# Performance work log

Measured on AMD Instinct MI355X. Metric: run time of the kernel, lower is better.

Reference implementation:

```python
"""Hybrid decoder block with parallel head groups (Hymba-style integration).

One layer, over all SEQ positions at once:
  h = x + 1/2 * SwiGLU_1(RMSNorm(h))                        (macaron half-step FFN, before mixing)
  u = RMSNorm(h); proj = u @ W_in                           (one combined input projection)
     columns -> [HGRN2 group: q | f | i | g] [short-conv group: B | C | v]
     HGRN2 group : 8 heads x 128, gated linear recurrence with state expansion, chunkwise, causal
     conv group  : y = B * conv_w3(C * v), depthwise causal width-3 convolution, 8 channel groups
  h = h + W_out(concat(groupnorm outputs))                  (one output projection)
  h = h + 1/2 * SwiGLU_2(RMSNorm(h))                        (macaron half-step FFN, after mixing)
  h = h + sigmoid(RMSNorm(h) @ W_pg) * (p[i] @ W_pe)        (per-layer input embedding)
  y = RMSNorm_final(h)
Inputs : x (BATCH, SEQ, D_MODEL), p (DEPTH, BATCH, SEQ, 256), parameters stacked over DEPTH.
Output : (BATCH, SEQ, D_MODEL).
"""
import jax, jax.numpy as jnp
from jax import lax

D_MODEL = 2048
BATCH = 4
SEQ = 2048
DEPTH = 1

PLE_DIM = 256
MIX_W = D_MODEL
HGRN_W = MIX_W // 2
CONV_W = MIX_W - HGRN_W
HGRN_HEAD_DIM = 128
HGRN_HEADS = HGRN_W // HGRN_HEAD_DIM
HGRN_CHUNK = 64
CONV_K = 3
CONV_GROUPS = 8
D_FF = 5632
EPS = 1e-6
MIX_IN = 4 * HGRN_W + 3 * CONV_W
SPLITS = [HGRN_W, 2 * HGRN_W, 3 * HGRN_W, 4 * HGRN_W,
          4 * HGRN_W + CONV_W, 4 * HGRN_W + 2 * CONV_W]


def rms_norm(x, g):
    xf = x.astype(jnp.float32)
    r = lax.rsqrt(jnp.mean(xf * xf, axis=-1, keepdims=True) + EPS)
    return (xf * r).astype(x.dtype) * g


def swiglu(x, w_gate, w_up, w_down):
    return (jax.nn.silu(x @ w_gate) * (x @ w_up)) @ w_down


def hgrn2_chunked(q, f_logit, v, lb):
    """HGRN2 recurrence. q, f_logit, v: (B, S, H, Dh); lb: (H, Dh) lower bound.
    f_t = lb + (1-lb) sigmoid(f_logit_t); k_t = 1 - f_t
    S_t = diag(f_t) S_{t-1} + k_t outer v_t ;  o_t = S_t^T silu(q_t)
    Chunkwise: intra-chunk masked pairwise decays, inter-chunk state carried by scan."""
    bsz, s, h, dh = q.shape
    nc = s // HGRN_CHUNK
    qf = jax.nn.silu(q.astype(jnp.float32))
    f = lb + (1.0 - lb) * jax.nn.sigmoid(f_logit.astype(jnp.float32))
    k = 1.0 - f
    log_f = jnp.log(f)
    vf = v.astype(jnp.float32)

    def to_chunks(a):
        return a.reshape(bsz, nc, HGRN_CHUNK, h, dh).transpose(1, 0, 3, 2, 4)

    qc, kc, vc, lc = to_chunks(qf), to_chunks(k), to_chunks(vf), to_chunks(log_f)
    bc = jnp.cumsum(lc, axis=-2)
    causal = jnp.tril(jnp.ones((HGRN_CHUNK, HGRN_CHUNK), dtype=bool))

    def step(state, xs):
        qx, kx, vx, bx = xs
        rel = bx[..., :, None, :] - bx[..., None, :, :]
        decay = jnp.exp(jnp.where(causal[:, :, None], rel, -jnp.inf))
        scores = jnp.einsum('bhtk,bhsk,bhtsk->bhts', qx, kx, decay)
        o = (jnp.einsum('bhts,bhsv->bhtv', scores, vx)
             + jnp.einsum('bhtk,bhkv->bhtv', qx * jnp.exp(bx), state))
        b_last = bx[..., -1:, :]
        state = (jnp.exp(b_last)[..., 0, :, None] * state
                 + jnp.einsum('bhsk,bhsv->bhkv', kx * jnp.exp(b_last - bx), vx))
        return state, o

    s0 = jnp.zeros((bsz, h, dh, dh), jnp.float32)
    _, o = lax.scan(step, s0, (qc, kc, vc, bc))
    return o.transpose(1, 0, 3, 2, 4).reshape(bsz, s, h, dh).astype(q.dtype)


def short_conv(b_gate, c_gate, v, w_conv):
    """y_t = B_t * sum_j w[j] * (C*v)_{t-2+j}, causal depthwise width-3. Inputs (B,S,Cw), w_conv (3,Cw)."""
    u = c_gate * v
    up = jnp.pad(u, ((0, 0), (CONV_K - 1, 0), (0, 0)))
    s = u.shape[1]
    y = w_conv[0] * up[:, 0:s] + w_conv[1] * up[:, 1:s + 1] + w_conv[2] * up[:, 2:s + 2]
    return b_gate * y


def setup_inputs(seed: int = 0) -> dict:
    key = jax.random.key(seed)
    ks = jax.random.split(key, 24)

    def w(k, shape, fan_in):
        return jax.random.normal(k, shape, jnp.float32) * (fan_in ** -0.5)

    def gain(k, shape):
        return 1.0 + 0.02 * jax.random.normal(k, shape, jnp.float32)

    return {
        "x": jax.random.normal(ks[0], (BATCH, SEQ, D_MODEL), jnp.float32),
        "p": jax.random.normal(ks[1], (DEPTH, BATCH, SEQ, PLE_DIM), jnp.float32),
        "norm_ffn1": gain(ks[2], (DEPTH, D_MODEL)),
        "ffn1_gate": w(ks[3], (DEPTH, D_MODEL, D_FF), D_MODEL),
        "ffn1_up": w(ks[4], (DEPTH, D_MODEL, D_FF), D_MODEL),
        "ffn1_down": w(ks[5], (DEPTH, D_FF, D_MODEL), D_FF),
        "norm_mix": gain(ks[6], (DEPTH, D_MODEL)),
        "w_in": w(ks[7], (DEPTH, D_MODEL, MIX_IN), D_MODEL),
        "conv_w": w(ks[8], (DEPTH, CONV_K, CONV_W), CONV_K),
        "hgrn_lb_logits": jax.random.normal(ks[9], (DEPTH + 1, HGRN_W), jnp.float32),
        "hgrn_norm": gain(ks[10], (DEPTH, HGRN_HEAD_DIM)),
        "conv_norm": gain(ks[11], (DEPTH, CONV_W)),
        "w_out": w(ks[12], (DEPTH, MIX_W, D_MODEL), MIX_W),
        "norm_ffn2": gain(ks[13], (DEPTH, D_MODEL)),
        "ffn2_gate": w(ks[14], (DEPTH, D_MODEL, D_FF), D_MODEL),
        "ffn2_up": w(ks[15], (DEPTH, D_MODEL, D_FF), D_MODEL),
        "ffn2_down": w(ks[16], (DEPTH, D_FF, D_MODEL), D_FF),
        "norm_ple": gain(ks[17], (DEPTH, D_MODEL)),
        "w_ple": w(ks[18], (DEPTH, PLE_DIM, D_MODEL), PLE_DIM),
        "w_ple_gate": w(ks[19], (DEPTH, D_MODEL, D_MODEL), D_MODEL),
        "norm_final": gain(ks[20], (D_MODEL,)),
    }


def reference(x, p, norm_ffn1, ffn1_gate, ffn1_up, ffn1_down, norm_mix, w_in, conv_w,
              hgrn_lb_logits, hgrn_norm, conv_norm, w_out, norm_ffn2, ffn2_gate, ffn2_up,
              ffn2_down, norm_ple, w_ple, w_ple_gate, norm_final):
    bsz, s, _ = x.shape
    lb_all = jnp.cumsum(jax.nn.softmax(hgrn_lb_logits.astype(jnp.float32), axis=0), axis=0)
    h = x
    for i in range(DEPTH):
        h = h + 0.5 * swiglu(rms_norm(h, norm_ffn1[i]), ffn1_gate[i], ffn1_up[i], ffn1_down[i])

        u = rms_norm(h, norm_mix[i])
        proj = u @ w_in[i]
        q, f_logit, v_h, g_h, b_c, c_c, v_c = jnp.split(proj, SPLITS, axis=-1)

        hd = (bsz, s, HGRN_HEADS, HGRN_HEAD_DIM)
        lb = lb_all[i].reshape(HGRN_HEADS, HGRN_HEAD_DIM)
        o_h = hgrn2_chunked(q.reshape(hd), f_logit.reshape(hd), v_h.reshape(hd), lb)
        o_h = rms_norm(o_h, hgrn_norm[i]) * jax.nn.silu(g_h.reshape(hd))
        o_h = o_h.reshape(bsz, s, HGRN_W)

        y_c = short_conv(b_c, c_c, v_c, conv_w[i])
        y_c = rms_norm(y_c.reshape(bsz, s, CONV_GROUPS, CONV_W // CONV_GROUPS),
                       conv_norm[i].reshape(CONV_GROUPS, CONV_W // CONV_GROUPS)).reshape(bsz, s, CONV_W)

        h = h + jnp.concatenate([o_h, y_c], axis=-1) @ w_out[i]

        h = h + 0.5 * swiglu(rms_norm(h, norm_ffn2[i]), ffn2_gate[i], ffn2_up[i], ffn2_down[i])

        gate = jax.nn.sigmoid(rms_norm(h, norm_ple[i]) @ w_ple_gate[i])
        h = h + gate * (p[i] @ w_ple[i])
    return rms_norm(h, norm_final)
```

## Files before the change

kernel.hip:

```cpp
#include <hip/hip_runtime.h>
#include <hip/hip_cooperative_groups.h>
#include <cstdio>
#include <cstdint>
namespace pg8 {
#define PG8_LAS __attribute__((address_space(3)))
typedef unsigned short bf16_t;
typedef short bf16x8 __attribute__((ext_vector_type(8)));
typedef float f32x4 __attribute__((ext_vector_type(4)));
typedef unsigned u32x4 __attribute__((ext_vector_type(4)));
constexpr int BM = 256, BK = 64, HALF = 128, HTB = HALF * BK * 2  , STAGE_BYTES = 8 * HTB, NXCD = 8, WGM = 8;

__host__ __device__ __forceinline__ int lds_byte(int r, int c) { const int st = (r >> 4) * 2 + (c >> 5), rr = r & 15, cc = c & 31, ob = rr * 64 + cc * 2; return st * 1024 + (ob ^ (((ob >> 9) & 1) << 5)); }
__host__ __device__ __forceinline__ void stage_rc(int b, int& R, int& C) { const int st = b / 1024, sb = b % 1024, swz = sb ^ (((sb >> 9) & 1) << 5); R = (st >> 1) * 16 + swz / 64; C = (st & 1) * 32 + (swz % 64) / 2; }
__host__ __device__ __forceinline__ int perm32(int rho) { const int n = rho >> 4, i = rho & 15; return 8 * (i >> 2) + 4 * n + (i & 3); }

struct Unit { int pm, pn; };
struct Gemm { const bf16_t* A; const bf16_t* Bt; int M, N, K; };

struct StaticOrder {
    int nM, nN, nwg, G, c;
    __host__ __device__ void init(int M, int N, int G_, int c_) { nM = M / BM; nN = N / BM; nwg = nM * nN; G = G_; c = c_; }
    __host__ __device__ bool next(int i, Unit& u) const {
        const long L = (long)i * G + c; if (L >= nwg) return false;
        int wgid = (int)L; { const int q = nwg / NXCD, r = nwg % NXCD, xcd = wgid % NXCD, off = wgid / NXCD; wgid = (xcd < r ? xcd * (q + 1) : r * (q + 1) + (xcd - r) * q) + off; }
// ... 95 lines not shown
        }
        if constexpr (ALIGN_EPI) { if (wr == 0) PG8_BAR; }
        if constexpr (!Epi::AFTER_DRAIN) { E(acc, cur, wr, wc, fr, fq); S.done(cur); }
        if (!has_next) break;
#pragma unroll
        for (int a = 0; a < 2; ++a)
#pragma unroll
            for (int b = 0; b < 2; ++b)
#pragma unroll
                for (int m = 0; m < 4; ++m)
#pragma unroll
                    for (int n = 0; n < 2; ++n) acc[a][b][m][n] = (f32x4){0.f, 0.f, 0.f, 0.f};
        cur = nxt; cA = nA; cB = nB; ++ui;
        if constexpr (ALIGN_EPI) { if (wr == 1) PG8_BAR; }
    }
    PG8_WAIT_V(0);
    if constexpr (!ALIGN_EPI) { if (wr == 0) PG8_BAR; }
    PG8_BAR;
    if constexpr (Epi::AFTER_DRAIN) { E.fused(acc, cur, wr, wc, fr, fq, lds, wid, lane); S.done(cur); }
#undef PG8_SA
#undef PG8_SB
#undef PG8_STAGE
#undef PG8_LDA
#undef PG8_LDB
#undef PG8_MMA
#undef PG8_WAIT_V
#undef PG8_WAIT_L
#undef PG8_BAR
#undef PG8_SCHED
}
}

namespace cg = cooperative_groups;
using pg8::bf16_t; using pg8::bf16x8; using pg8::f32x4; using pg8::u32x4; using pg8::Unit;
__device__ __forceinline__ unsigned cvt_pk_bf16(float lo, float hi) { unsigned r; asm volatile("v_cvt_pk_bf16_f32 %0, %1, %2" : "=v"(r) : "v"(lo), "v"(hi)); return r; }
#define LAS __attribute__((address_space(3)))
typedef unsigned u32x2 __attribute__((ext_vector_type(2)));
typedef float f32x2v __attribute__((ext_vector_type(2)));

constexpr int M_TOK = 8192, DM = 2048, FF = 5632, HW = 1024, CW = 1024, MIXIN = 7168, PLE = 256, SEQ = 2048;
constexpr float EPS = 1e-6f;
constexpr size_t MiB = 1ull << 20;
constexpr size_t WS_W1GU = 0, WS_W1D = 44 * MiB, WS_WIN = 66 * MiB, WS_WOUT = 94 * MiB, WS_W2GU = 102 * MiB, WS_W2D = 146 * MiB,
                 WS_WPG = 168 * MiB, WS_WPE = 176 * MiB, WS_PB = 177 * MiB, WS_XB = 181 * MiB, WS_MIX = 213 * MiB, WS_G = 245 * MiB,
                 WS_QS = 245 * MiB, WS_VH = 261 * MiB, WS_GH = 277 * MiB, WS_BC = 293 * MiB, WS_UC = 309 * MiB, WS_LF = 325 * MiB,
                 WS_S = 357 * MiB, WS_PLE = 0, WS_SS = 389 * MiB, WS_DD = 389 * MiB + 512 * 1024, WS_BAR = 390 * MiB + 512 * 1024, WS_END = 391 * MiB, WS_U = 0;
constexpr int LDS_BYTES = 144 * 1024;
constexpr int NPHASE = 12;

__device__ __forceinline__ float bf2f(bf16_t b) { return __uint_as_float(((unsigned)b) << 16); }
__device__ __forceinline__ float bflo(unsigned w) { return __uint_as_float(w << 16); }
__device__ __forceinline__ float bfhi(unsigned w) { return __uint_as_float(w & 0xffff0000u); }
__device__ __forceinline__ float wave_sum(float v) {
#pragma unroll
    for (int o = 1; o < 64; o <<= 1) v += __shfl_xor(v, o);
    return v;
}
__device__ __forceinline__ float fsigmoid(float x) { return __builtin_amdgcn_rcpf(1.0f + __expf(-x)); }
__device__ __forceinline__ float fsilu(float x) { return x * fsigmoid(x); }
__device__ __forceinline__ float rinv_of(float ss) { return rsqrtf(ss * (1.0f / DM) + EPS); }

struct EpiGateUp {
    static constexpr bool PERM = true, AFTER_DRAIN = false;
    bf16_t* G; const float* ss;
    __device__ __forceinline__ void operator()(const f32x4 (&acc)[2][2][4][2], const Unit& u, int wr, int wc, int fr, int fq) const {
        const int row0 = u.pm * 256 + wr * 64 + fr, col0 = u.pn * 128 + wc * 32 + 8 * fq;
#pragma unroll
        for (int ai = 0; ai < 2; ++ai)
#pragma unroll
            for (int m = 0; m < 4; ++m) {
                const int r = row0 + ai * 128 + m * 16; const float ri = rinv_of(ss[r]);
                float v[8];
#pragma unroll
                for (int n = 0; n < 2; ++n)
#pragma unroll
                    for (int j = 0; j < 4; ++j) v[n * 4 + j] = fsilu(acc[ai][0][m][n][j] * ri) * (acc[ai][1][m][n][j] * ri);
                u32x4 w; w.x = cvt_pk_bf16(v[0], v[1]); w.y = cvt_pk_bf16(v[2], v[3]); w.z = cvt_pk_bf16(v[4], v[5]); w.w = cvt_pk_bf16(v[6], v[7]);
                *(u32x4*)(G + (size_t)r * FF + col0) = w;
            }
    }
};
struct EpiResid {
    static constexpr bool PERM = true, AFTER_DRAIN = false;
    const float* R; float* H; bf16_t* XB; float* ss_out; float scale;
    __device__ __forceinline__ void operator()(f32x4 (&acc)[2][2][4][2], const Unit& u, int wr, int wc, int fr, int fq) const {
        const int row0 = u.pm * 256 + wr * 64 + fr, col0 = u.pn * 256 + wc * 32 + 8 * fq;
#pragma unroll
        for (int ai = 0; ai < 2; ++ai) {
#pragma unroll
            for (int m = 0; m < 4; ++m)
#pragma unroll
                for (int bj = 0; bj < 2; ++bj) {
                    const size_t off = (size_t)(row0 + ai * 128 + m * 16) * DM + col0 + bj * 128;
                    acc[ai][bj][m][0] = *(const f32x4*)(R + off) + acc[ai][bj][m][0] * scale; acc[ai][bj][m][1] = *(const f32x4*)(R + off + 4) + acc[ai][bj][m][1] * scale;
                }
            asm volatile("" ::: "memory");
#pragma unroll
            for (int m = 0; m < 4; ++m) {
                const int r = row0 + ai * 128 + m * 16; float sq = 0.f;
#pragma unroll
                for (int bj = 0; bj < 2; ++bj) {
                    const size_t off = (size_t)r * DM + col0 + bj * 128;
                    const f32x4 v0 = acc[ai][bj][m][0], v1 = acc[ai][bj][m][1];
                    *(f32x4*)(H + off) = v0; *(f32x4*)(H + off + 4) = v1;
                    u32x4 w; w.x = cvt_pk_bf16(v0[0], v0[1]); w.y = cvt_pk_bf16(v0[2], v0[3]); w.z = cvt_pk_bf16(v1[0], v1[1]); w.w = cvt_pk_bf16(v1[2], v1[3]);
                    *(u32x4*)(XB + off) = w;
                    sq += (v0[0] * v0[0] + v0[1] * v0[1]) + (v0[2] * v0[2] + v0[3] * v0[3]) + (v1[0] * v1[0] + v1[1] * v1[1]) + (v1[2] * v1[2] + v1[3] * v1[3]);
                }
                sq += __shfl_xor(sq, 16); sq += __shfl_xor(sq, 32);
                if (fq == 0) atomicAdd(ss_out + r, sq);
            }
            asm volatile("" ::: "memory");
        }
    }
};
struct EpiMixIn {
    static constexpr bool PERM = true, AFTER_DRAIN = false;
    const float* ss; const float* lbl;
    bf16_t *QS, *UC; float* LF;
    __device__ __forceinline__ void operator()(const f32x4 (&acc)[2][2][4][2], const Unit& u, int wr, int wc, int fr, int fq) const {
        const int row0 = u.pm * 256 + wr * 64 + fr; const int sec = u.pn >> 2;
        if (u.pn >= 20) {
            const int col0 = (u.pn - 20) * 128 + wc * 32 + 8 * fq;
#pragma unroll
            for (int ai = 0; ai < 2; ++ai)
#pragma unroll
                for (int m = 0; m < 4; ++m) {
                    const int r = row0 + ai * 128 + m * 16; const float ri = rinv_of(ss[r]); const float ri2 = ri * ri;
                    float v[8];
#pragma unroll
                    for (int n = 0; n < 2; ++n)
#pragma unroll
                        for (int j = 0; j < 4; ++j) v[n * 4 + j] = acc[ai][0][m][n][j] * acc[ai][1][m][n][j] * ri2;
                    u32x4 w; w.x = cvt_pk_bf16(v[0], v[1]); w.y = cvt_pk_bf16(v[2], v[3]); w.z = cvt_pk_bf16(v[4], v[5]); w.w = cvt_pk_bf16(v[6], v[7]);
                    *(u32x4*)(UC + (size_t)r * CW + col0) = w;
                }
            return;
        }
        const int col0 = (u.pn & 3) * 256 + wc * 32 + 8 * fq;
        if (sec == 1) {
#pragma unroll
            for (int bj = 0; bj < 2; ++bj)
#pragma unroll
                for (int n = 0; n < 2; ++n) {
                    const int c = col0 + bj * 128 + 4 * n; const f32x4 l0 = *(const f32x4*)(lbl + c), l1 = *(const f32x4*)(lbl + 1024 + c);
                    f32x4 lb; lb[0] = fsigmoid(l0[0] - l1[0]); lb[1] = fsigmoid(l0[1] - l1[1]); lb[2] = fsigmoid(l0[2] - l1[2]); lb[3] = fsigmoid(l0[3] - l1[3]);
#pragma unroll
                    for (int ai = 0; ai < 2; ++ai)
#pragma unroll
                        for (int m = 0; m < 4; ++m) {
                            const int r = row0 + ai * 128 + m * 16; const float ri = rinv_of(ss[r]);
                            const f32x4 x = acc[ai][bj][m][n]; f32x4 o;
                            o[0] = __logf(lb[0] + (1.0f - lb[0]) * fsigmoid(x[0] * ri)); o[1] = __logf(lb[1] + (1.0f - lb[1]) * fsigmoid(x[1] * ri));
                            o[2] = __logf(lb[2] + (1.0f - lb[2]) * fsigmoid(x[2] * ri)); o[3] = __logf(lb[3] + (1.0f - lb[3]) * fsigmoid(x[3] * ri));
                            *(f32x4*)(LF + (size_t)r * HW + c) = o;
                        }
                }
            return;
        }
        bf16_t* dst = QS + (size_t)(sec == 0 ? 0 : sec - 1) * ((size_t)M_TOK * HW);
        const bool act = (sec == 0 || sec == 3);
#pragma unroll
        for (int ai = 0; ai < 2; ++ai)
#pragma unroll
            for (int m = 0; m < 4; ++m) {
                const int r = row0 + ai * 128 + m * 16; const float ri = rinv_of(ss[r]);
#pragma unroll
                for (int bj = 0; bj < 2; ++bj) {
                    float v[8];
#pragma unroll
                    for (int n = 0; n < 2; ++n)
#pragma unroll
                        for (int j = 0; j < 4; ++j) { const float x = acc[ai][bj][m][n][j] * ri; v[n * 4 + j] = act ? fsilu(x) : x; }
                    u32x4 w; w.x = cvt_pk_bf16(v[0], v[1]); w.y = cvt_pk_bf16(v[2], v[3]); w.z = cvt_pk_bf16(v[4], v[5]); w.w = cvt_pk_bf16(v[6], v[7]);
                    *(u32x4*)(dst + (size_t)r * HW + col0 + bj * 128) = w;
                }
            }
    }
};
struct EpiStoreBf16 {
    static constexpr bool PERM = true, AFTER_DRAIN = false;
    bf16_t* O;
    __device__ __forceinline__ void operator()(const f32x4 (&acc)[2][2][4][2], const Unit& u, int wr, int wc, int fr, int fq) const {
        const int row0 = u.pm * 256 + wr * 64 + fr, col0 = u.pn * 256 + wc * 32 + 8 * fq;
#pragma unroll
        for (int ai = 0; ai < 2; ++ai)
#pragma unroll
            for (int m = 0; m < 4; ++m) {
                const int r = row0 + ai * 128 + m * 16;
#pragma unroll
                for (int bj = 0; bj < 2; ++bj) {
                    const f32x4 v0 = acc[ai][bj][m][0], v1 = acc[ai][bj][m][1];
                    u32x4 w; w.x = cvt_pk_bf16(v0[0], v0[1]); w.y = cvt_pk_bf16(v0[2], v0[3]); w.z = cvt_pk_bf16(v1[0], v1[1]); w.w = cvt_pk_bf16(v1[2], v1[3]);
                    *(u32x4*)(O + (size_t)r * DM + col0 + bj * 128) = w;
                }
            }
    }
};
struct EpiPleGate {
    static constexpr bool PERM = true, AFTER_DRAIN = false;
    float* H; const bf16_t* P; const float* ss;
    __device__ __forceinline__ void operator()(f32x4 (&acc)[2][2][4][2], const Unit& u, int wr, int wc, int fr, int fq) const {
        const int row0 = u.pm * 256 + wr * 64 + fr, col0 = u.pn * 256 + wc * 32 + 8 * fq;
#pragma unroll
        for (int ai = 0; ai < 2; ++ai) {
#pragma unroll
            for (int m = 0; m < 4; ++m) {
                const int r = row0 + ai * 128 + m * 16; const float ri = rinv_of(ss[r]);
#pragma unroll
                for (int bj = 0; bj < 2; ++bj) {
                    const size_t off = (size_t)r * DM + col0 + bj * 128;
                    const u32x4 pw = *(const u32x4*)(P + off);
                    f32x4 v0 = *(const f32x4*)(H + off), v1 = *(const f32x4*)(H + off + 4);
                    const f32x4 a0 = acc[ai][bj][m][0], a1 = acc[ai][bj][m][1];
                    v0[0] += fsigmoid(a0[0] * ri) * bflo(pw.x); v0[1] += fsigmoid(a0[1] * ri) * bfhi(pw.x);
                    v0[2] += fsigmoid(a0[2] * ri) * bflo(pw.y); v0[3] += fsigmoid(a0[3] * ri) * bfhi(pw.y);
                    v1[0] += fsigmoid(a1[0] * ri) * bflo(pw.z); v1[1] += fsigmoid(a1[1] * ri) * bfhi(pw.z);
                    v1[2] += fsigmoid(a1[2] * ri) * bflo(pw.w); v1[3] += fsigmoid(a1[3] * ri) * bfhi(pw.w);
                    acc[ai][bj][m][0] = v0; acc[ai][bj][m][1] = v1;
                }
            }
            asm volatile("" ::: "memory");
#pragma unroll
            for (int m = 0; m < 4; ++m)
#pragma unroll
                for (int bj = 0; bj < 2; ++bj) {
                    const size_t off = (size_t)(row0 + ai * 128 + m * 16) * DM + col0 + bj * 128;
                    *(f32x4*)(H + off) = acc[ai][bj][m][0]; *(f32x4*)(H + off + 4) = acc[ai][bj][m][1];
                }
            asm volatile("" ::: "memory");
        }
    }
};

template <int MODE>
__device__ __forceinline__ void p0_item(const float* W, const float* W2, const float* gain, int K, int N, bf16_t* WT, LAS float* scr, int item, int lane) {
    const int nblk_k = K / 64; const int nb = item / nblk_k, kb = item % nblk_k; const int k0 = 64 * kb, n0 = 32 * nb;
    const float* src = W; int c0 = n0;
    if (MODE == 1) { const int t = n0 >> 8, bj = (n0 >> 7) & 1, c = n0 & 127; src = bj ? W2 : W; c0 = 128 * t + c; }
    if (MODE == 2) { if (n0 >= 5120) { const int tt = n0 - 5120; const int t = tt >> 8, bj = (tt >> 7) & 1, c = tt & 127; c0 = 5120 + 1024 * bj + 128 * t + c; } }
    float v[32], gg[32];
    const float* sp = src + (size_t)(k0 + (lane >> 5)) * N + c0 + (lane & 31);
#pragma unroll
    for (int i = 0; i < 32; ++i) v[i] = sp[(size_t)(2 * i) * N];
    if (gain) {
#pragma unroll
        for (int i = 0; i < 32; ++i) gg[i] = gain[k0 + 2 * i + (lane >> 5)];
#pragma unroll
        for (int i = 0; i < 32; ++i) v[i] *= gg[i];
    }
#pragma unroll
    for (int i = 0; i < 32; ++i) scr[(2 * i + (lane >> 5)) * 33 + (lane & 31)] = v[i];
    asm volatile("s_waitcnt lgkmcnt(0)" ::: "memory");
    const int c = lane & 7;
#pragma unroll
    for (int j = 0; j < 4; ++j) { const int n = (lane >> 3) + 8 * j; const LAS float* s = scr + (8 * c) * 33 + n;
        u32x4 o; o.x = cvt_pk_bf16(s[0 * 33], s[1 * 33]); o.y = cvt_pk_bf16(s[2 * 33], s[3 * 33]); o.z = cvt_pk_bf16(s[4 * 33], s[5 * 33]); o.w = cvt_pk_bf16(s[6 * 33], s[7 * 33]);
        *(u32x4*)(WT + (size_t)(n0 + n) * K + k0 + 8 * c) = o; }
    asm volatile("s_waitcnt lgkmcnt(0)" ::: "memory");
}

struct Args { const float* in[21]; float* out; unsigned char* ws; int ph_lo, ph_hi; };

constexpr int CV_I0 = 32 * 352, CV_I1 = 88 * 64, CV_I2 = 32 * 224, CV_I3 = 32 * 64, CV_I7 = 4 * 64;
constexpr int CV_END = 2 * CV_I0 + 2 * CV_I1 + CV_I2 + 2 * CV_I3 + CV_I7, CV_T1 = CV_END - 10000, CV_T0 = CV_T1 - 10000;
__device__ __forceinline__ void conv_range(const Args& a, LAS unsigned char* lds, int wave, int lane, int lo, int hi, int w0, int nw) {
    unsigned char* ws = a.ws;
    LAS float* scr = (LAS float*)(lds + wave * 16384);
    for (int it = lo + w0; it < hi; it += nw) {
        int r = it;
        if (r < CV_I0) { p0_item<1>(a.in[3], a.in[4], a.in[2], DM, FF, (bf16_t*)(ws + WS_W1GU), scr, r, lane); continue; } r -= CV_I0;
        if (r < CV_I2) { p0_item<2>(a.in[7], nullptr, a.in[6], DM, MIXIN, (bf16_t*)(ws + WS_WIN), scr, r, lane); continue; } r -= CV_I2;
        if (r < CV_I3) { p0_item<0>(a.in[12], nullptr, nullptr, DM, DM, (bf16_t*)(ws + WS_WOUT), scr, r, lane); continue; } r -= CV_I3;
        if (r < CV_I3) { p0_item<0>(a.in[19], nullptr, a.in[17], DM, DM, (bf16_t*)(ws + WS_WPG), scr, r, lane); continue; } r -= CV_I3;
        if (r < CV_I7) { p0_item<0>(a.in[18], nullptr, nullptr, PLE, DM, (bf16_t*)(ws + WS_WPE), scr, r, lane); continue; } r -= CV_I7;
        if (r < CV_I1) { p0_item<0>(a.in[16], nullptr, nullptr, FF, DM, (bf16_t*)(ws + WS_W2D), scr, r, lane); continue; } r -= CV_I1;
        if (r < CV_I0) { p0_item<1>(a.in[14], a.in[15], a.in[13], DM, FF, (bf16_t*)(ws + WS_W2GU), scr, r, lane); continue; } r -= CV_I0;
        p0_item<0>(a.in[5], nullptr, nullptr, FF, DM, (bf16_t*)(ws + WS_W1D), scr, r, lane);
    }
}
__device__ __forceinline__ void conv_tail(const Args& a, LAS unsigned char* lds, int wave, int lane, int nunits, int lo, int hi, int vc) {
    const int r = nunits % (int)gridDim.x;
    if (r == 0) { conv_range(a, lds, wave, lane, lo, hi, vc * 8 + wave, gridDim.x * 8); return; }
    if (vc >= r) conv_range(a, lds, wave, lane, lo, hi, (vc - r) * 8 + wave, ((int)gridDim.x - r) * 8);
}

__device__ __forceinline__ void phase0(const Args& a, LAS unsigned char* lds, int wave, int lane) {
    unsigned char* ws = a.ws;
    const int gw = blockIdx.x * 8 + wave, NGW = gridDim.x * 8;
    conv_range(a, lds, wave, lane, 0, CV_T0, gw, NGW);
    float* SS = (float*)(ws + WS_SS);
    for (int m = gw; m < M_TOK; m += NGW) {
        const f32x4* xr = (const f32x4*)(a.in[0] + (size_t)m * DM) + lane; u32x2* xb = (u32x2*)((bf16_t*)(ws + WS_XB) + (size_t)m * DM) + lane;
        float s = 0.f;
#pragma unroll
        for (int j = 0; j < 8; ++j) { const f32x4 v = xr[64 * j]; s += (v[0] * v[0] + v[1] * v[1]) + (v[2] * v[2] + v[3] * v[3]);
            u32x2 w; w.x = cvt_pk_bf16(v[0], v[1]); w.y = cvt_pk_bf16(v[2], v[3]); xb[64 * j] = w; }
        s = wave_sum(s);
        if (lane == 0) { SS[m] = s; SS[8192 + m] = 0.f; SS[16384 + m] = 0.f; SS[24576 + m] = 0.f; }
    }
    { const int gt = blockIdx.x * 512 + threadIdx.x, NT = gridDim.x * 512;
      for (int i = gt; i < M_TOK * PLE / 4; i += NT) { const f32x4 v = ((const f32x4*)a.in[1])[i]; u32x2 w; w.x = cvt_pk_bf16(v[0], v[1]); w.y = cvt_pk_bf16(v[2], v[3]); ((u32x2*)(ws + WS_PB))[i] = w; } }
}

constexpr int HP = 136, VP = 72;
constexpr int L_QT = 0, L_QH = L_QT + 64 * HP * 2, L_KA = L_QH + 64 * HP * 2, L_KB = L_KA + 64 * HP * 2, L_ST = L_KB + 32 * HP * 2, L_VT = L_ST + 128 * HP * 2,
              L_P = L_VT + 128 * VP * 2, L_SEG = L_P + 64 * VP * 2, L_PART = L_SEG + 4 * 128 * 4, L_RINV = L_PART + 8 * 64 * 4, L_HEND = L_RINV + 256, L_KT = 0;
static_assert(L_HEND <= LDS_BYTES, "LDS");
#define MFMA16(a, b, c) __builtin_amdgcn_mfma_f32_16x16x32_bf16((a), (b), (c), 0, 0, 0)
__device__ __forceinline__ bf16_t f2bf(float x) { return (bf16_t)(cvt_pk_bf16(x, 0.f) & 0xffffu); }

__device__ __forceinline__ void hgrn_pass_a(const Args& a, LAS unsigned char* lds, int wave, int lane) {
    unsigned char* ws = a.ws;
    const float* LF = (const float*)(ws + WS_LF); const bf16_t* VH = (const bf16_t*)(ws + WS_VH); float* U = (float*)(ws + WS_U); float* Dd = (float*)(ws + WS_DD);
// ... 100 lines not shown
#pragma unroll
        for (int i = 0; i < 16; ++i) { lf[i] = LF[(size_t)(row0 + 16 * sg + i) * HW + cb + k]; qh[i] = QS[(size_t)(row0 + 16 * sg + i) * HW + cb + k]; }
        u32x4 vv[2], sv[4];
#pragma unroll
        for (int j = 0; j < 2; ++j) { const int idx = tid + 512 * j; vv[j] = *(const u32x4*)(VH + (size_t)(row0 + (idx >> 4)) * HW + cb + 8 * (idx & 15)); }
#pragma unroll
        for (int j = 0; j < 4; ++j) { const int idx = tid + 512 * j; sv[j] = *(const u32x4*)(SP + (size_t)item * 16384 + (idx >> 4) * 128 + 8 * (idx & 15)); }
        float run = 0.f;
#pragma unroll
        for (int i = 0; i < 16; ++i) { run += lf[i]; b[i] = run; }
        SEG[sg * 128 + k] = run;
        __syncthreads();
        const float s0 = SEG[k], s1 = SEG[128 + k], s2 = SEG[256 + k];
        const float pre = sg == 0 ? 0.f : (sg == 1 ? s0 : (sg == 2 ? s0 + s1 : s0 + s1 + s2));
        const float beta1 = s0 + s1, beta = sg >= 2 ? beta1 : 0.f;
#pragma unroll
        for (int i = 0; i < 16; ++i) {
            const int s = 16 * sg + i; const float bi = pre + b[i], kk = 1.0f - __expf(lf[i]), qv = bf2f(qh[i]);
            QT[s * HP + k] = f2bf(qv * __expf(bi - beta)); QH[s * HP + k] = f2bf(qv * __expf(bi));
            KA[s * HP + k] = f2bf(kk * __expf(fminf(beta - bi, 80.f)));
            if (sg < 2) KB[s * HP + k] = f2bf(kk * __expf(beta1 - bi));
        }
#pragma unroll
        for (int j = 0; j < 2; ++j) { const int idx = tid + 512 * j, s = idx >> 4, v0 = 8 * (idx & 15);
            VT[(v0 + 0) * VP + s] = (bf16_t)(vv[j].x & 0xffffu); VT[(v0 + 1) * VP + s] = (bf16_t)(vv[j].x >> 16);
            VT[(v0 + 2) * VP + s] = (bf16_t)(vv[j].y & 0xffffu); VT[(v0 + 3) * VP + s] = (bf16_t)(vv[j].y >> 16);
            VT[(v0 + 4) * VP + s] = (bf16_t)(vv[j].z & 0xffffu); VT[(v0 + 5) * VP + s] = (bf16_t)(vv[j].z >> 16);
            VT[(v0 + 6) * VP + s] = (bf16_t)(vv[j].w & 0xffffu); VT[(v0 + 7) * VP + s] = (bf16_t)(vv[j].w >> 16); }
#pragma unroll
        for (int j = 0; j < 4; ++j) { const int idx = tid + 512 * j; *(LAS u32x4*)(ST + (idx >> 4) * HP + 8 * (idx & 15)) = sv[j]; }
        __syncthreads();
#pragma unroll
        for (int pp = 0; pp < 2; ++pp) {
            const int p = wave + 8 * pp, tt = p >> 2, st = p & 3;
            f32x4 acc = {0.f, 0.f, 0.f, 0.f};
            if (st <= tt) {
                const LAS bf16_t* kb = (tt >= 2 && st < 2) ? KB : KA;
#pragma unroll
                for (int ks = 0; ks < 4; ++ks) { const bf16x8 af = *(const LAS bf16x8*)(QT + (16 * tt + fr) * HP + ks * 32 + fq * 8), bfr = *(const LAS bf16x8*)(kb + (16 * st + fr) * HP + ks * 32 + fq * 8);
                    acc = MFMA16(af, bfr, acc); }
            }
#pragma unroll
            for (int r = 0; r < 4; ++r) { const bool keep = (st < tt) || (st == tt && fr <= 4 * fq + r); P[(16 * tt + 4 * fq + r) * VP + 16 * st + fr] = f2bf(keep ? acc[r] : 0.f); }
        }
        __syncthreads();
        bf16x8 bs[4], bv[2];
#pragma unroll
        for (int ks = 0; ks < 4; ++ks) bs[ks] = *(const LAS bf16x8*)(ST + (16 * wave + fr) * HP + ks * 32 + fq * 8);
#pragma unroll
        for (int ks = 0; ks < 2; ++ks) bv[ks] = *(const LAS bf16x8*)(VT + (16 * wave + fr) * VP + ks * 32 + fq * 8);
        f32x4 o[4];
#pragma unroll
        for (int tt = 0; tt < 4; ++tt) {
            f32x4 acc = {0.f, 0.f, 0.f, 0.f};
#pragma unroll
            for (int ks = 0; ks < 4; ++ks) { const bf16x8 af = *(const LAS bf16x8*)(QH + (16 * tt + fr) * HP + ks * 32 + fq * 8); acc = MFMA16(af, bs[ks], acc); }
            { const bf16x8 af = *(const LAS bf16x8*)(P + (16 * tt + fr) * VP + fq * 8); acc = MFMA16(af, bv[0], acc); }
            if (tt >= 2) { const bf16x8 af = *(const LAS bf16x8*)(P + (16 * tt + fr) * VP + 32 + fq * 8); acc = MFMA16(af, bv[1], acc); }
            o[tt] = acc;
        }
#pragma unroll
        for (int tt = 0; tt < 4; ++tt)
#pragma unroll
            for (int r = 0; r < 4; ++r) { float x = o[tt][r] * o[tt][r]; x += __shfl_xor(x, 1); x += __shfl_xor(x, 2); x += __shfl_xor(x, 4); x += __shfl_xor(x, 8);
                if (fr == 0) PART[wave * 64 + 16 * tt + 4 * fq + r] = x; }
        __syncthreads();
        if (tid < 64) { float s = 0.f;
#pragma unroll
            for (int w = 0; w < 8; ++w) s += PART[w * 64 + tid];
            RINV[tid] = rsqrtf(s * (1.0f / 128) + EPS); }
        __syncthreads();
        const float hnv = hn[16 * wave + fr];
#pragma unroll
        for (int tt = 0; tt < 4; ++tt)
#pragma unroll
            for (int r = 0; r < 4; ++r) { const int t = 16 * tt + 4 * fq + r; const size_t row = (size_t)(row0 + t);
                const float g = bf2f(GH[row * HW + cb + 16 * wave + fr]);
                MIX[row * DM + cb + 16 * wave + fr] = f2bf(o[tt][r] * RINV[t] * hnv * g); }
        __syncthreads();
    }
}

__device__ __forceinline__ void phase_final(const Args& a, int wave, int lane) {
    const int gw = blockIdx.x * 8 + wave, NGW = gridDim.x * 8; const float* gF = a.in[20];
    for (int m = gw; m < M_TOK; m += NGW) {
        f32x4* xr = (f32x4*)(a.out + (size_t)m * DM) + lane; f32x4 v[8]; float s = 0.f;
#pragma unroll
        for (int j = 0; j < 8; ++j) { v[j] = xr[64 * j]; s += (v[j][0] * v[j][0] + v[j][1] * v[j][1]) + (v[j][2] * v[j][2] + v[j][3] * v[j][3]); }
        const float ri = rinv_of(wave_sum(s));
#pragma unroll
        for (int j = 0; j < 8; ++j) { const f32x4 g = ((const f32x4*)gF)[64 * j + lane]; xr[64 * j] = v[j] * ri * g; }
    }
}

#define XB_TMO      128
#define XB_XCNT(j)  (256  + 64 * (j))
#define XB_XSUB(j)  (1280 + 64 * (j))
#define XB_XGEN(j)  (2304 + 64 * (j))
#define XB_TOP      3328
#define XB_TOPGEN   3392
#define XCD_BAR_WORDS 3456
#define XB_SPIN_CAP (1u << 18)

__device__ __forceinline__ unsigned xb_ld(unsigned* p)              { return __hip_atomic_load(p, __ATOMIC_RELAXED, __HIP_MEMORY_SCOPE_AGENT); }
__device__ __forceinline__ unsigned xb_add(unsigned* p, unsigned v) { return __hip_atomic_fetch_add(p, v, __ATOMIC_RELAXED, __HIP_MEMORY_SCOPE_AGENT); }
__device__ __forceinline__ unsigned xb_xcc_id() { return (unsigned)__builtin_amdgcn_s_getreg((3 << 11) | 20) & 0xFu; }
#define XB_SPIN(cond, bar) do { unsigned _sp = 0; while (cond) { __builtin_amdgcn_s_sleep(1); \
    if ((++_sp & 255u) == 0u) { if (xb_ld(&(bar)[XB_TMO])) break; if (_sp > XB_SPIN_CAP) { atomicAdd(&(bar)[XB_TMO], 1u); break; } } } } while (0)

struct XcdBarrier {
    unsigned* bar; unsigned x;
    volatile LAS unsigned* st;
};

__device__ __forceinline__ XcdBarrier xcd_barrier_post(unsigned* bar, volatile LAS unsigned* st) {
    XcdBarrier b; b.bar = bar; b.x = xb_xcc_id(); b.st = st;
    if (threadIdx.x == 0) (void)xb_add(&bar[XB_XCNT(b.x)], 1u);
    return b;
}
__device__ __forceinline__ void xcd_barrier_complete(unsigned* bar, unsigned x, unsigned& nloc, unsigned& nx) {
    const unsigned G = gridDim.x * gridDim.y * gridDim.z;
    unsigned sum, cnt, mine, sp = 0u;
    for (;;) {
        sum = 0u; cnt = 0u; mine = 0u;
#pragma unroll
        for (unsigned j = 0; j < 16; ++j) { const unsigned c = xb_ld(&bar[XB_XCNT(j)]); sum += c; cnt += (c > 0u) ? 1u : 0u; mine = (j == x) ? c : mine; }
        if (sum == G) break;
        __builtin_amdgcn_s_sleep(1);
        if ((++sp & 255u) == 0u) { if (xb_ld(&bar[XB_TMO])) break; if (sp > XB_SPIN_CAP) { atomicAdd(&bar[XB_TMO], 1u); break; } }
    }
    nloc = mine > 0u ? mine : 1u; nx = cnt > 0u ? cnt : 1u;
}

__device__ __forceinline__ void xcd_barrier(const XcdBarrier& b) {
    asm volatile("s_waitcnt vmcnt(0)" ::: "memory");
    __syncthreads();
    if (threadIdx.x == 0) {
        unsigned* bar = b.bar;
        __builtin_amdgcn_s_waitcnt(0);
        unsigned nloc = b.st[0], nx = b.st[1];
        if (nloc == 0u) { xcd_barrier_complete(bar, b.x, nloc, nx); b.st[0] = nloc; b.st[1] = nx; }
        const unsigned old = xb_add(&bar[XB_XSUB(b.x)], 1u);
        const unsigned gen = old / nloc;
        if (old + 1u == (gen + 1u) * nloc) {
            __builtin_amdgcn_fence(__ATOMIC_RELEASE, "agent");
            asm volatile("s_waitcnt vmcnt(0)" ::: "memory");
            const unsigned og = xb_add(&bar[XB_TOP], 1u);
            const unsigned tg = og / nx;
            if (og + 1u == (tg + 1u) * nx) xb_add(&bar[XB_TOPGEN], 1u);
            else XB_SPIN(xb_ld(&bar[XB_TOPGEN]) == tg, bar);
            __builtin_amdgcn_fence(__ATOMIC_ACQUIRE, "agent");
            xb_add(&bar[XB_XGEN(b.x)], 1u);
            asm volatile("s_waitcnt vmcnt(0)" ::: "memory");
        } else {
            XB_SPIN(xb_ld(&bar[XB_XGEN(b.x)]) == gen, bar);
            __builtin_amdgcn_fence(__ATOMIC_ACQUIRE, "agent");
            asm volatile("s_waitcnt vmcnt(0)" ::: "memory");
        }
    }
    __syncthreads();
}


template <class Epi>
__device__ __forceinline__ void run_gemm(LAS unsigned char* lds, const bf16_t* A, const bf16_t* Bt, int N, int K, const Epi& E, int vc) {
    pg8::Gemm g; g.A = A; g.Bt = Bt; g.M = M_TOK; g.N = N; g.K = K;
    pg8::StaticOrder S; S.init(M_TOK, N, (int)gridDim.x, vc);
    pg8::gemm_phase<Epi, pg8::StaticOrder, true, true>(lds, g, S, E);
}
struct TailOrder {
    int c, n;
    __device__ __forceinline__ bool next(int i, Unit& u) const { if (c < 0) return false; const int L = i * n + c; if (L >= 256) return false; u.pm = L >> 3; u.pn = L & 7; return true; }
    __device__ __forceinline__ void a_ready(const Unit&) const {}
    __device__ __forceinline__ void done(const Unit&) const {}
};

__global__ void __launch_bounds__(512, 2) fwd_kernel(Args a) {
    extern __shared__ __attribute__((aligned(16))) unsigned char lds_raw[];
    LAS unsigned char* lds = (LAS unsigned char*)lds_raw;
    cg::grid_group grid = cg::this_grid();
    volatile LAS unsigned* xst = (volatile LAS unsigned*)(lds + LDS_BYTES - 16);
    if (threadIdx.x < 4) xst[threadIdx.x] = 0u;
    __syncthreads();
    XcdBarrier xbar = xcd_barrier_post((unsigned*)(a.ws + WS_BAR), xst);
    unsigned* cen = (unsigned*)(a.ws + WS_BAR) + 3584;
    if (threadIdx.x == 0) xst[2] = xb_add(&cen[64 * xbar.x], 1u);
    if (a.ph_lo == 0 && a.ph_hi == NPHASE) grid.sync();
    int vc = blockIdx.x;
    if (a.ph_lo == 0 && a.ph_hi == NPHASE && gridDim.x == 256) {
        bool even = true;
#pragma unroll
        for (int j = 0; j < 8; ++j) even = even && (xb_ld(&cen[64 * j]) == 32u);
        if (even) vc = (int)xst[2] * 8 + (int)xbar.x;
    }
    vc = __builtin_amdgcn_readfirstlane(vc);
    const int tid = threadIdx.x, lane = tid & 63, wave = __builtin_amdgcn_readfirstlane(tid >> 6);
    unsigned char* ws = a.ws;
    float* SS = (float*)(ws + WS_SS);
    bf16_t* XB = (bf16_t*)(ws + WS_XB); bf16_t* G = (bf16_t*)(ws + WS_G); bf16_t* MIX = (bf16_t*)(ws + WS_MIX);
#define PH(i) if (a.ph_lo <= (i) && (i) < a.ph_hi)
#define SYNC(i) if (a.ph_lo <= (i) && (i) + 1 < a.ph_hi) { xcd_barrier(xbar); }
    PH(0) { phase0(a, lds, wave, lane); } SYNC(0)
    PH(1) { EpiGateUp E; E.G = G; E.ss = SS; run_gemm(lds, XB, (const bf16_t*)(ws + WS_W1GU), 2 * FF, DM, E, vc); conv_tail(a, lds, wave, lane, 32 * 44, CV_T1, CV_END, vc); } SYNC(1)
    PH(2) { EpiResid E; E.R = a.in[0]; E.H = a.out; E.XB = XB; E.ss_out = SS + 8192; E.scale = 0.5f; run_gemm(lds, G, (const bf16_t*)(ws + WS_W1D), DM, FF, E, vc); } SYNC(2)
    PH(3) { EpiMixIn E; E.ss = SS + 8192; E.lbl = a.in[9]; E.QS = (bf16_t*)(ws + WS_QS);
            E.UC = (bf16_t*)(ws + WS_UC); E.LF = (float*)(ws + WS_LF); run_gemm(lds, XB, (const bf16_t*)(ws + WS_WIN), MIXIN, DM, E, vc); conv_tail(a, lds, wave, lane, 32 * 28, CV_T0, CV_T1, vc); } SYNC(3)
    PH(4) { hgrn_pass_a(a, lds, wave, lane); } SYNC(4)
    PH(5) { hgrn_scan(a); conv_mixer(a, wave, lane); } SYNC(5)
    PH(6) { hgrn_pass_c(a, lds, wave, lane); } SYNC(6)
    PH(7) { EpiResid E; E.R = a.out; E.H = a.out; E.XB = XB; E.ss_out = SS + 16384; E.scale = 1.0f; run_gemm(lds, MIX, (const bf16_t*)(ws + WS_WOUT), DM, DM, E, vc); } SYNC(7)
    PH(8) { EpiGateUp E; E.G = G; E.ss = SS + 16384; run_gemm(lds, XB, (const bf16_t*)(ws + WS_W2GU), 2 * FF, DM, E, vc);
            { const int r = (32 * 44) % (int)gridDim.x; TailOrder T; T.n = (int)gridDim.x - r; T.c = vc - r;
              EpiStoreBf16 E2; E2.O = (bf16_t*)(ws + WS_PLE); int kp = PLE; asm volatile("" : "+s"(kp));
              pg8::Gemm g2; g2.A = (const bf16_t*)(ws + WS_PB); g2.Bt = (const bf16_t*)(ws + WS_WPE); g2.M = M_TOK; g2.N = DM; g2.K = kp;
              pg8::gemm_phase<EpiStoreBf16, TailOrder, true, true>(lds, g2, T, E2); } } SYNC(8)
    PH(9) { EpiResid E; E.R = a.out; E.H = a.out; E.XB = XB; E.ss_out = SS + 24576; E.scale = 0.5f; run_gemm(lds, G, (const bf16_t*)(ws + WS_W2D), DM, FF, E, vc); } SYNC(9)
    PH(10) { EpiPleGate E; E.H = a.out; E.P = (const bf16_t*)(ws + WS_PLE); E.ss = SS + 24576; run_gemm(lds, XB, (const bf16_t*)(ws + WS_WPG), DM, DM, E, vc); } SYNC(10)
    PH(11) { phase_final(a, wave, lane); }
#undef PH
#undef SYNC
}

#ifndef MK_MULTI
#define MK_MULTI 0
#endif
extern "C" void kernel_launch(void* const* d_in, const int* in_sizes, int n_in, void* d_out, int out_size, void* d_ws, size_t ws_size, hipStream_t stream) {
    static int grid = 0;
    if (grid == 0) {
        if (n_in != 21 || out_size != M_TOK * DM || ws_size < WS_END) { fprintf(stderr, "kernel_launch: unexpected shapes (n_in %d out %d ws %zu need %zu)\n", n_in, out_size, ws_size, (size_t)WS_END); grid = -1; return; }
        int dev = 0, cus = 0, per_cu = 0;
        hipGetDevice(&dev); hipDeviceGetAttribute(&cus, hipDeviceAttributeMultiprocessorCount, dev);
        if (hipFuncSetAttribute((const void*)fwd_kernel, hipFuncAttributeMaxDynamicSharedMemorySize, LDS_BYTES) != hipSuccess) { fprintf(stderr, "kernel_launch: hipFuncSetAttribute failed\n"); grid = -1; return; }
        if (hipOccupancyMaxActiveBlocksPerMultiprocessor(&per_cu, (const void*)fwd_kernel, 512, LDS_BYTES) != hipSuccess || per_cu < 1) { fprintf(stderr, "kernel_launch: occupancy query failed (%d)\n", per_cu); grid = -1; return; }
        grid = cus * per_cu;
    }
    if (grid < 0) return;
    Args a{};
    for (int i = 0; i < 21; ++i) a.in[i] = (const float*)d_in[i];
    a.out = (float*)d_out; a.ws = (unsigned char*)d_ws;
#if MK_MULTI
    for (int p = 0; p < NPHASE; ++p) { a.ph_lo = p; a.ph_hi = p + 1; hipLaunchKernelGGL(fwd_kernel, dim3(grid), dim3(512), LDS_BYTES, stream, a); }
#else
    a.ph_lo = 0; a.ph_hi = NPHASE;
    if (hipMemsetAsync((char*)d_ws + WS_BAR, 0, 4096 * 4, stream) != hipSuccess) { fprintf(stderr, "kernel_launch: memset failed\n"); return; }
    void* args[] = {&a};
    hipError_t e = hipLaunchCooperativeKernel((void*)fwd_kernel, dim3(grid), dim3(512), args, LDS_BYTES, stream);
    if (e != hipSuccess) fprintf(stderr, "cooperative launch failed: %s (grid %d)\n", hipGetErrorString(e), grid);
#endif
}
```

Baseline: 1.647 ms.

## Keep residual stream in bf16 instead of fp32 across epilogues

The residual epilogues now read the running hidden state from the bf16 copy (XB) and stop writing the fp32 hidden state to the output buffer. The PLE-gate epilogue writes its bf16 result into the free MIX workspace, and the final RMSNorm reads that bf16 buffer before writing fp32 output. This removes several full fp32 reads and writes of the token-by-model-width residual per layer, reducing memory traffic. In exchange, the residual is rounded to bf16 after every step, which lowers numerical accuracy.

```diff
diff --git a/kernel.hip b/kernel.hip
--- a/kernel.hip
+++ b/kernel.hip
@@ -201,7 +201,7 @@
 };
 struct EpiResid {
     static constexpr bool PERM = true, AFTER_DRAIN = false;
-    const float* R; float* H; bf16_t* XB; float* ss_out; float scale;
+    bf16_t* XB; float* ss_out; float scale;
     __device__ __forceinline__ void operator()(f32x4 (&acc)[2][2][4][2], const Unit& u, int wr, int wc, int fr, int fq) const {
         const int row0 = u.pm * 256 + wr * 64 + fr, col0 = u.pn * 256 + wc * 32 + 8 * fq;
 #pragma unroll
@@ -211,7 +211,9 @@
 #pragma unroll
                 for (int bj = 0; bj < 2; ++bj) {
                     const size_t off = (size_t)(row0 + ai * 128 + m * 16) * DM + col0 + bj * 128;
-                    acc[ai][bj][m][0] = *(const f32x4*)(R + off) + acc[ai][bj][m][0] * scale; acc[ai][bj][m][1] = *(const f32x4*)(R + off + 4) + acc[ai][bj][m][1] * scale;
+                    const u32x4 xw = *(const u32x4*)(XB + off);
+                    f32x4 r0, r1; r0[0] = bflo(xw.x); r0[1] = bfhi(xw.x); r0[2] = bflo(xw.y); r0[3] = bfhi(xw.y); r1[0] = bflo(xw.z); r1[1] = bfhi(xw.z); r1[2] = bflo(xw.w); r1[3] = bfhi(xw.w);
+                    acc[ai][bj][m][0] = r0 + acc[ai][bj][m][0] * scale; acc[ai][bj][m][1] = r1 + acc[ai][bj][m][1] * scale;
                 }
             asm volatile("" ::: "memory");
 #pragma unroll
@@ -221,7 +223,6 @@
                 for (int bj = 0; bj < 2; ++bj) {
                     const size_t off = (size_t)r * DM + col0 + bj * 128;
                     const f32x4 v0 = acc[ai][bj][m][0], v1 = acc[ai][bj][m][1];
-                    *(f32x4*)(H + off) = v0; *(f32x4*)(H + off + 4) = v1;
                     u32x4 w; w.x = cvt_pk_bf16(v0[0], v0[1]); w.y = cvt_pk_bf16(v0[2], v0[3]); w.z = cvt_pk_bf16(v1[0], v1[1]); w.w = cvt_pk_bf16(v1[2], v1[3]);
                     *(u32x4*)(XB + off) = w;
                     sq += (v0[0] * v0[0] + v0[1] * v0[1]) + (v0[2] * v0[2] + v0[3] * v0[3]) + (v1[0] * v1[0] + v1[1] * v1[1]) + (v1[2] * v1[2] + v1[3] * v1[3]);
@@ -318,37 +319,27 @@
 };
 struct EpiPleGate {
     static constexpr bool PERM = true, AFTER_DRAIN = false;
-    float* H; const bf16_t* P; const float* ss;
+    const bf16_t* XB; const bf16_t* P; bf16_t* H4; const float* ss;
     __device__ __forceinline__ void operator()(f32x4 (&acc)[2][2][4][2], const Unit& u, int wr, int wc, int fr, int fq) const {
         const int row0 = u.pm * 256 + wr * 64 + fr, col0 = u.pn * 256 + wc * 32 + 8 * fq;
 #pragma unroll
-        for (int ai = 0; ai < 2; ++ai) {
+        for (int ai = 0; ai < 2; ++ai)
 #pragma unroll
             for (int m = 0; m < 4; ++m) {
                 const int r = row0 + ai * 128 + m * 16; const float ri = rinv_of(ss[r]);
 #pragma unroll
                 for (int bj = 0; bj < 2; ++bj) {
                     const size_t off = (size_t)r * DM + col0 + bj * 128;
-                    const u32x4 pw = *(const u32x4*)(P + off);
-                    f32x4 v0 = *(const f32x4*)(H + off), v1 = *(const f32x4*)(H + off + 4);
+                    const u32x4 pw = *(const u32x4*)(P + off), xw = *(const u32x4*)(XB + off);
                     const f32x4 a0 = acc[ai][bj][m][0], a1 = acc[ai][bj][m][1];
-                    v0[0] += fsigmoid(a0[0] * ri) * bflo(pw.x); v0[1] += fsigmoid(a0[1] * ri) * bfhi(pw.x);
-                    v0[2] += fsigmoid(a0[2] * ri) * bflo(pw.y); v0[3] += fsigmoid(a0[3] * ri) * bfhi(pw.y);
-                    v1[0] += fsigmoid(a1[0] * ri) * bflo(pw.z); v1[1] += fsigmoid(a1[1] * ri) * bfhi(pw.z);
-                    v1[2] += fsigmoid(a1[2] * ri) * bflo(pw.w); v1[3] += fsigmoid(a1[3] * ri) * bfhi(pw.w);
-                    acc[ai][bj][m][0] = v0; acc[ai][bj][m][1] = v1;
+                    u32x4 w;
+                    w.x = cvt_pk_bf16(bflo(xw.x) + fsigmoid(a0[0] * ri) * bflo(pw.x), bfhi(xw.x) + fsigmoid(a0[1] * ri) * bfhi(pw.x));
+                    w.y = cvt_pk_bf16(bflo(xw.y) + fsigmoid(a0[2] * ri) * bflo(pw.y), bfhi(xw.y) + fsigmoid(a0[3] * ri) * bfhi(pw.y));
+                    w.z = cvt_pk_bf16(bflo(xw.z) + fsigmoid(a1[0] * ri) * bflo(pw.z), bfhi(xw.z) + fsigmoid(a1[1] * ri) * bfhi(pw.z));
+                    w.w = cvt_pk_bf16(bflo(xw.w) + fsigmoid(a1[2] * ri) * bflo(pw.w), bfhi(xw.w) + fsigmoid(a1[3] * ri) * bfhi(pw.w));
+                    *(u32x4*)(H4 + off) = w;
                 }
             }
-            asm volatile("" ::: "memory");
-#pragma unroll
-            for (int m = 0; m < 4; ++m)
-#pragma unroll
-                for (int bj = 0; bj < 2; ++bj) {
-                    const size_t off = (size_t)(row0 + ai * 128 + m * 16) * DM + col0 + bj * 128;
-                    *(f32x4*)(H + off) = acc[ai][bj][m][0]; *(f32x4*)(H + off + 4) = acc[ai][bj][m][1];
-                }
-            asm volatile("" ::: "memory");
-        }
     }
 };
 
@@ -615,14 +606,20 @@
 }
 
 __device__ __forceinline__ void phase_final(const Args& a, int wave, int lane) {
-    const int gw = blockIdx.x * 8 + wave, NGW = gridDim.x * 8; const float* gF = a.in[20];
+    const int gw = blockIdx.x * 8 + wave, NGW = gridDim.x * 8; const float* gF = a.in[20]; const bf16_t* H4 = (const bf16_t*)(a.ws + WS_MIX);
     for (int m = gw; m < M_TOK; m += NGW) {
-        f32x4* xr = (f32x4*)(a.out + (size_t)m * DM) + lane; f32x4 v[8]; float s = 0.f;
-#pragma unroll
-        for (int j = 0; j < 8; ++j) { v[j] = xr[64 * j]; s += (v[j][0] * v[j][0] + v[j][1] * v[j][1]) + (v[j][2] * v[j][2] + v[j][3] * v[j][3]); }
+        const u32x4* hr = (const u32x4*)(H4 + (size_t)m * DM) + lane; u32x4 w[4]; float s = 0.f;
+#pragma unroll
+        for (int j = 0; j < 4; ++j) { w[j] = hr[64 * j];
+            s += (bflo(w[j].x) * bflo(w[j].x) + bfhi(w[j].x) * bfhi(w[j].x)) + (bflo(w[j].y) * bflo(w[j].y) + bfhi(w[j].y) * bfhi(w[j].y))
+               + (bflo(w[j].z) * bflo(w[j].z) + bfhi(w[j].z) * bfhi(w[j].z)) + (bflo(w[j].w) * bflo(w[j].w) + bfhi(w[j].w) * bfhi(w[j].w)); }
         const float ri = rinv_of(wave_sum(s));
-#pragma unroll
-        for (int j = 0; j < 8; ++j) { const f32x4 g = ((const f32x4*)gF)[64 * j + lane]; xr[64 * j] = v[j] * ri * g; }
+        f32x4* orow = (f32x4*)(a.out + (size_t)m * DM);
+#pragma unroll
+        for (int j = 0; j < 4; ++j) { const int c = (64 * j + lane) * 8; const f32x4 g0 = *(const f32x4*)(gF + c), g1 = *(const f32x4*)(gF + c + 4);
+            f32x4 o0, o1; o0[0] = bflo(w[j].x) * ri * g0[0]; o0[1] = bfhi(w[j].x) * ri * g0[1]; o0[2] = bflo(w[j].y) * ri * g0[2]; o0[3] = bfhi(w[j].y) * ri * g0[3];
+            o1[0] = bflo(w[j].z) * ri * g1[0]; o1[1] = bfhi(w[j].z) * ri * g1[1]; o1[2] = bflo(w[j].w) * ri * g1[2]; o1[3] = bfhi(w[j].w) * ri * g1[3];
+            orow[c / 4] = o0; orow[c / 4 + 1] = o1; }
     }
 }
 
@@ -735,20 +732,20 @@
 #define SYNC(i) if (a.ph_lo <= (i) && (i) + 1 < a.ph_hi) { xcd_barrier(xbar); }
     PH(0) { phase0(a, lds, wave, lane); } SYNC(0)
     PH(1) { EpiGateUp E; E.G = G; E.ss = SS; run_gemm(lds, XB, (const bf16_t*)(ws + WS_W1GU), 2 * FF, DM, E, vc); conv_tail(a, lds, wave, lane, 32 * 44, CV_T1, CV_END, vc); } SYNC(1)
-    PH(2) { EpiResid E; E.R = a.in[0]; E.H = a.out; E.XB = XB; E.ss_out = SS + 8192; E.scale = 0.5f; run_gemm(lds, G, (const bf16_t*)(ws + WS_W1D), DM, FF, E, vc); } SYNC(2)
+    PH(2) { EpiResid E; E.XB = XB; E.ss_out = SS + 8192; E.scale = 0.5f; run_gemm(lds, G, (const bf16_t*)(ws + WS_W1D), DM, FF, E, vc); } SYNC(2)
     PH(3) { EpiMixIn E; E.ss = SS + 8192; E.lbl = a.in[9]; E.QS = (bf16_t*)(ws + WS_QS);
             E.UC = (bf16_t*)(ws + WS_UC); E.LF = (float*)(ws + WS_LF); run_gemm(lds, XB, (const bf16_t*)(ws + WS_WIN), MIXIN, DM, E, vc); conv_tail(a, lds, wave, lane, 32 * 28, CV_T0, CV_T1, vc); } SYNC(3)
     PH(4) { hgrn_pass_a(a, lds, wave, lane); } SYNC(4)
     PH(5) { hgrn_scan(a); conv_mixer(a, wave, lane); } SYNC(5)
     PH(6) { hgrn_pass_c(a, lds, wave, lane); } SYNC(6)
-    PH(7) { EpiResid E; E.R = a.out; E.H = a.out; E.XB = XB; E.ss_out = SS + 16384; E.scale = 1.0f; run_gemm(lds, MIX, (const bf16_t*)(ws + WS_WOUT), DM, DM, E, vc); } SYNC(7)
+    PH(7) { EpiResid E; E.XB = XB; E.ss_out = SS + 16384; E.scale = 1.0f; run_gemm(lds, MIX, (const bf16_t*)(ws + WS_WOUT), DM, DM, E, vc); } SYNC(7)
     PH(8) { EpiGateUp E; E.G = G; E.ss = SS + 16384; run_gemm(lds, XB, (const bf16_t*)(ws + WS_W2GU), 2 * FF, DM, E, vc);
             { const int r = (32 * 44) % (int)gridDim.x; TailOrder T; T.n = (int)gridDim.x - r; T.c = vc - r;
               EpiStoreBf16 E2; E2.O = (bf16_t*)(ws + WS_PLE); int kp = PLE; asm volatile("" : "+s"(kp));
               pg8::Gemm g2; g2.A = (const bf16_t*)(ws + WS_PB); g2.Bt = (const bf16_t*)(ws + WS_WPE); g2.M = M_TOK; g2.N = DM; g2.K = kp;
               pg8::gemm_phase<EpiStoreBf16, TailOrder, true, true>(lds, g2, T, E2); } } SYNC(8)
-    PH(9) { EpiResid E; E.R = a.out; E.H = a.out; E.XB = XB; E.ss_out = SS + 24576; E.scale = 0.5f; run_gemm(lds, G, (const bf16_t*)(ws + WS_W2D), DM, FF, E, vc); } SYNC(9)
-    PH(10) { EpiPleGate E; E.H = a.out; E.P = (const bf16_t*)(ws + WS_PLE); E.ss = SS + 24576; run_gemm(lds, XB, (const bf16_t*)(ws + WS_WPG), DM, DM, E, vc); } SYNC(10)
+    PH(9) { EpiResid E; E.XB = XB; E.ss_out = SS + 24576; E.scale = 0.5f; run_gemm(lds, G, (const bf16_t*)(ws + WS_W2D), DM, FF, E, vc); } SYNC(9)
+    PH(10) { EpiPleGate E; E.XB = XB; E.H4 = MIX; E.P = (const bf16_t*)(ws + WS_PLE); E.ss = SS + 24576; run_gemm(lds, XB, (const bf16_t*)(ws + WS_WPG), DM, DM, E, vc); } SYNC(10)
     PH(11) { phase_final(a, wave, lane); }
 #undef PH
 #undef SYNC
```

Result: faster. 1.577 ms (-4.2%).
